# Kernel optimization log

Measured on AMD Instinct MI355X. Metric: run time of the kernel, lower is better.

The kernel has to match this reference:

```python
"""Hybrid decoder trunk: DEPTH layers of parallel head groups (Hymba-style).

Each layer:
  h = h + W_out [ MoBA(q_a,k_a,v_a) || swish(g) * HeadRMS(Retention(q_r,k_r,v_r)) ],
      where [q_a|k_a|v_a|q_r|k_r|v_r|g] = RMSNorm(h) @ W_in (one combined projection)
  h = h + SwiGLU(RMSNorm(h))
  h = h + sigmoid(RMSNorm(h) @ W_pg) * (p[i] @ W_pp)     (per-layer input embedding)
then a final RMSNorm.

Inputs: x (BATCH, SEQ, D_MODEL) f32, p (DEPTH, BATCH, SEQ, 256) f32, stacked per-layer weights.
Output: (BATCH, SEQ, D_MODEL).
"""
import jax, jax.numpy as jnp
from jax import lax

D_MODEL = 1024
BATCH = 4
SEQ = 4096
DEPTH = 2

PLE_DIM = 256
ATTN_HEAD_DIM = 64
ATTN_WIDTH = D_MODEL // 2
ATTN_HEADS = ATTN_WIDTH // ATTN_HEAD_DIM
RET_WIDTH = D_MODEL - ATTN_WIDTH
RET_HEADS = 4
RET_HEAD_DIM = RET_WIDTH // RET_HEADS
MIX_WIDTH = ATTN_WIDTH + RET_WIDTH
IN_WIDTH = 3 * ATTN_WIDTH + 4 * RET_WIDTH
SPLITS = [ATTN_WIDTH, 2 * ATTN_WIDTH, 3 * ATTN_WIDTH,
          3 * ATTN_WIDTH + RET_WIDTH, 3 * ATTN_WIDTH + 2 * RET_WIDTH,
          3 * ATTN_WIDTH + 3 * RET_WIDTH]
MOBA_BLOCK = 256
MOBA_TOPK = 3
MOBA_QCHUNK = 32
RET_CHUNK = 256
ROPE_BASE = 10000.0
D_FF = -(-8 * D_MODEL // (3 * 256)) * 256
EPS = 1e-6


def rms_norm(x, g):
    xf = x.astype(jnp.float32)
    y = xf * lax.rsqrt(jnp.mean(xf * xf, axis=-1, keepdims=True) + EPS)
    return (y * g.astype(jnp.float32)).astype(x.dtype)


def split_heads(t, n_heads):
    b, s, w = t.shape
    return t.reshape(b, s, n_heads, w // n_heads).transpose(0, 2, 1, 3)


def merge_heads(t):
    b, h, s, d = t.shape
    return t.transpose(0, 2, 1, 3).reshape(b, s, h * d)


def moba_attention(q, k, v):
    """Causal MoBA. q,k,v: (B,H,S,d), S a multiple of MOBA_BLOCK with >= MOBA_TOPK+1 blocks."""
    B, H, S, d = q.shape
    nb = S // MOBA_BLOCK
    scale = d ** -0.5
    kb = k.reshape(B, H, nb, MOBA_BLOCK, d)
    vb = v.reshape(B, H, nb, MOBA_BLOCK, d)
    k_mean = jnp.mean(kb.astype(jnp.float32), axis=3)
    gate = jnp.einsum('bhsd,bhnd->bhsn', q.astype(jnp.float32), k_mean)
    q_blk = jnp.arange(S) // MOBA_BLOCK
    past = jnp.arange(nb)[None, :] < q_blk[:, None]
    gate = jnp.where(past, gate, -jnp.inf)
    _, top_idx = lax.top_k(gate, MOBA_TOPK)
    bi = jnp.arange(B)[:, None, None, None]
    hi = jnp.arange(H)[None, :, None, None]
    n_chunks = S // MOBA_QCHUNK

    def chunk_fn(c):
        start = c * MOBA_QCHUNK
        blk = start // MOBA_BLOCK
        qc = lax.dynamic_slice_in_dim(q, start, MOBA_QCHUNK, axis=2)
        idx = lax.dynamic_slice_in_dim(top_idx, start, MOBA_QCHUNK, axis=2)
        valid = idx < blk
        kg = kb[bi, hi, idx]
        vg = vb[bi, hi, idx]
        s_sel = jnp.einsum('bhqd,bhqnkd->bhqnk', qc, kg).astype(jnp.float32) * scale
        s_sel = jnp.where(valid[..., None], s_sel, -jnp.inf)
        k_own = lax.dynamic_index_in_dim(kb, blk, axis=2, keepdims=False)
        v_own = lax.dynamic_index_in_dim(vb, blk, axis=2, keepdims=False)
        s_own = jnp.einsum('bhqd,bhkd->bhqk', qc, k_own).astype(jnp.float32) * scale
        qpos = start % MOBA_BLOCK + jnp.arange(MOBA_QCHUNK)
        kpos = jnp.arange(MOBA_BLOCK)
        s_own = jnp.where(kpos[None, :] <= qpos[:, None], s_own, -jnp.inf)
        logits = jnp.concatenate(
            [s_sel.reshape(B, H, MOBA_QCHUNK, MOBA_TOPK * MOBA_BLOCK), s_own], axis=-1)
        probs = jax.nn.softmax(logits, axis=-1)
        p_sel = probs[..., :MOBA_TOPK * MOBA_BLOCK].reshape(
            B, H, MOBA_QCHUNK, MOBA_TOPK, MOBA_BLOCK).astype(v.dtype)
        p_own = probs[..., MOBA_TOPK * MOBA_BLOCK:].astype(v.dtype)
        return (jnp.einsum('bhqnk,bhqnkd->bhqd', p_sel, vg)
                + jnp.einsum('bhqk,bhkd->bhqd', p_own, v_own))

    outs = lax.map(chunk_fn, jnp.arange(n_chunks))
    return outs.transpose(1, 2, 0, 3, 4).reshape(B, H, S, d)


def rotary(x, pos):
    """RetNet rotation (interleaved pairs). x: (B,H,S,d) f32."""
    d = x.shape[-1]
    inv = 1.0 / (ROPE_BASE ** jnp.linspace(0.0, 1.0, d // 2, dtype=jnp.float32))
    ang = pos[:, None].astype(jnp.float32) * inv[None, :]
    sin, cos = jnp.sin(ang), jnp.cos(ang)
    x1, x2 = x[..., 0::2], x[..., 1::2]
    out = jnp.stack([x1 * cos - x2 * sin, x1 * sin + x2 * cos], axis=-1)
    return out.reshape(x.shape)


def retention(q, k, v):
    """Chunkwise-recurrent multi-scale retention. q,k,v: (B,H,S,d) f32, S multiple of RET_CHUNK."""
    B, H, S, dk = q.shape
    dv = v.shape[-1]
    C = RET_CHUNK
    nc = S // C
    log_g = jnp.log1p(-jnp.exp2(-5.0 - jnp.arange(H, dtype=jnp.float32)))
    qc = q.reshape(B, H, nc, C, dk)
    kc = k.reshape(B, H, nc, C, dk)
    vc = v.reshape(B, H, nc, C, dv)
    i = jnp.arange(C, dtype=jnp.float32)
    rel = i[:, None] - i[None, :]
    dmask = jnp.where(rel[None] >= 0,
                      jnp.exp(jnp.maximum(rel, 0.0)[None] * log_g[:, None, None]), 0.0)
    scores = jnp.einsum('bhnid,bhnjd->bhnij', qc, kc) * dmask[None, :, None]
    y_inner = jnp.einsum('bhnij,bhnjv->bhniv', scores, vc)
    k_dec = jnp.exp((C - 1 - i)[None, :] * log_g[:, None])
    kv = jnp.einsum('bhnjd,bhnjv->bhndv', kc * k_dec[None, :, None, :, None], vc)
    g_chunk = jnp.exp(C * log_g)[None, :, None, None]

    def step(state, kv_n):
        return state * g_chunk + kv_n, state

    _, states = lax.scan(step, jnp.zeros((B, H, dk, dv), jnp.float32),
                         kv.transpose(2, 0, 1, 3, 4))
    states = states.transpose(1, 2, 0, 3, 4)
    q_dec = jnp.exp((i + 1.0)[None, :] * log_g[:, None])
    y_cross = jnp.einsum('bhnid,bhndv->bhniv', qc * q_dec[None, :, None, :, None], states)
    return (y_inner + y_cross).reshape(B, H, S, dv)


def hybrid_layer(h, p_i, attn_norm_g, w_in, ret_norm_g, w_out, ffn_norm_g,
                 w_ffn_in, w_ffn_out, ple_norm_g, w_ple_gate, w_ple_proj):
    B, S, _ = h.shape
    s_pad = max(-(-S // MOBA_BLOCK) * MOBA_BLOCK, (MOBA_TOPK + 1) * MOBA_BLOCK)
    u = rms_norm(h, attn_norm_g) @ w_in
    u = jnp.pad(u, ((0, 0), (0, s_pad - S), (0, 0)))
    aq, ak, av, rq, rk, rv, rg = jnp.split(u, SPLITS, axis=-1)
    a = moba_attention(split_heads(aq, ATTN_HEADS), split_heads(ak, ATTN_HEADS),
                       split_heads(av, ATTN_HEADS))
    a = merge_heads(a)
    pos = jnp.arange(s_pad)
    rqh = rotary(split_heads(rq, RET_HEADS).astype(jnp.float32), pos)
    rkh = rotary(split_heads(rk, RET_HEADS).astype(jnp.float32), pos) * (RET_HEAD_DIM ** -0.5)
    r = retention(rqh, rkh, split_heads(rv, RET_HEADS).astype(jnp.float32))
    r = r * lax.rsqrt(jnp.mean(r * r, axis=-1, keepdims=True) + EPS)
    r = r * ret_norm_g.astype(jnp.float32).reshape(1, RET_HEADS, 1, RET_HEAD_DIM)
    r = (jax.nn.silu(rg.astype(jnp.float32)) * merge_heads(r)).astype(h.dtype)
    mix = jnp.concatenate([a, r], axis=-1)[:, :S]
    h = h + mix @ w_out
    z = rms_norm(h, ffn_norm_g) @ w_ffn_in
    zg, zu = jnp.split(z, [D_FF], axis=-1)
    h = h + (jax.nn.silu(zg) * zu) @ w_ffn_out
    gate = jax.nn.sigmoid(rms_norm(h, ple_norm_g) @ w_ple_gate)
    h = h + gate * (p_i @ w_ple_proj)
    return h


def setup_inputs(seed: int = 0) -> dict:
    key = jax.random.key(seed)
    ks = jax.random.split(key, 16)
    f32 = jnp.float32

    def w(k, shape, fan_in):
        return jax.random.normal(k, shape, f32) * (fan_in ** -0.5)

    def gain(k, shape):
        return 1.0 + 0.05 * jax.random.normal(k, shape, f32)

    return {
        "x": jax.random.normal(ks[0], (BATCH, SEQ, D_MODEL), f32),
        "p": jax.random.normal(ks[1], (DEPTH, BATCH, SEQ, PLE_DIM), f32),
        "attn_norm_g": gain(ks[2], (DEPTH, D_MODEL)),
        "w_in": w(ks[3], (DEPTH, D_MODEL, IN_WIDTH), D_MODEL),
        "ret_norm_g": gain(ks[4], (DEPTH, RET_WIDTH)),
        "w_out": w(ks[5], (DEPTH, MIX_WIDTH, D_MODEL), MIX_WIDTH),
        "ffn_norm_g": gain(ks[6], (DEPTH, D_MODEL)),
        "w_ffn_in": w(ks[7], (DEPTH, D_MODEL, 2 * D_FF), D_MODEL),
        "w_ffn_out": w(ks[8], (DEPTH, D_FF, D_MODEL), D_FF),
        "ple_norm_g": gain(ks[9], (DEPTH, D_MODEL)),
        "w_ple_gate": w(ks[10], (DEPTH, D_MODEL, D_MODEL), D_MODEL),
        "w_ple_proj": w(ks[11], (DEPTH, PLE_DIM, D_MODEL), PLE_DIM),
        "final_norm_g": gain(ks[12], (D_MODEL,)),
    }


def reference(x, p, attn_norm_g, w_in, ret_norm_g, w_out, ffn_norm_g, w_ffn_in,
              w_ffn_out, ple_norm_g, w_ple_gate, w_ple_proj, final_norm_g):
    h = x
    for i in range(DEPTH):
        h = hybrid_layer(h, p[i], attn_norm_g[i], w_in[i], ret_norm_g[i], w_out[i],
                         ffn_norm_g[i], w_ffn_in[i], w_ffn_out[i], ple_norm_g[i],
                         w_ple_gate[i], w_ple_proj[i])
    return rms_norm(h, final_norm_g)
```

## Files before the change

### kernel.hip

```cpp
#include <hip/hip_runtime.h>
#include <hip/hip_cooperative_groups.h>
#include <hip/hip_bf16.h>
#include <cstdio>
#include <cstdint>
#include <cmath>
__device__ __forceinline__ int fresh_tid() { int t = threadIdx.x; asm volatile("" : "+v"(t)); return t; }
namespace pg8 {
#define PG8_LAS __attribute__((address_space(3)))
typedef unsigned short bf16_t;
typedef short bf16x8 __attribute__((ext_vector_type(8)));
typedef float f32x4 __attribute__((ext_vector_type(4)));
typedef unsigned u32x4 __attribute__((ext_vector_type(4)));
constexpr int BM = 256, BK = 64, HALF = 128, HTB = HALF * BK * 2  , STAGE_BYTES = 8 * HTB, NXCD = 8, WGM = 8;

__host__ __device__ __forceinline__ int lds_byte(int r, int c) { const int st = (r >> 4) * 2 + (c >> 5), rr = r & 15, cc = c & 31, ob = rr * 64 + cc * 2; return st * 1024 + (ob ^ (((ob >> 9) & 1) << 5)); }
__host__ __device__ __forceinline__ void stage_rc(int b, int& R, int& C) { const int st = b / 1024, sb = b % 1024, swz = sb ^ (((sb >> 9) & 1) << 5); R = (st >> 1) * 16 + swz / 64; C = (st & 1) * 32 + (swz % 64) / 2; }
__host__ __device__ __forceinline__ int perm32(int rho) { const int n = rho >> 4, i = rho & 15; return 8 * (i >> 2) + 4 * n + (i & 3); }

struct Unit { int pm, pn; };
struct Gemm { const bf16_t* A; const bf16_t* Bt; int M, N, K; };

struct StaticOrder {
    int nM, nN, nwg, G, c;
    __host__ __device__ void init(int M, int N, int G_, int c_) { nM = M / BM; nN = N / BM; nwg = nM * nN; G = G_; c = c_; }
// ... 437 lines not shown
  #define GAPB(MF,X,B) do{ MF; X[B]=EX(X[B]); X[B+1]=EX(X[B+1]); X[B+2]=EX(X[B+2]); X[B+3]=EX(X[B+3]); PIN(X); SBAR(); }while(0)
  #define VRD(i) do{ vlo[i]=vtr(vp_+(((i)>>2)*4096+((i)&3)*1024)); vhi[i]=vtr(vp_+(((i)>>2)*4096+((i)&3)*1024+512)); }while(0)
  #define KRD(G,j) do{ if(G){ kload2(kf,kp0+sl_next,j); SBAR(); } }while(0)
  #define STEP(C0,C1,P0,P1,t,GK,GV,GL) do{ const unsigned long long selm_=__ballot((qsel&(1u<<(((t)-1)>>2)))!=0u); SBAR(); \
    const lds_cptr vp_=vp0+sl_prev; \
    VRD(0); SBAR(); float sacc=(P0[0]+P0[1]); \
    GAPA(C0=__builtin_amdgcn_mfma_f32_32x32x16_bf16(kf[0],qr[0],negm,0,0,0), P0[2],P0[3],P0[4],P0[5],     pw0[0]=PKW(P0,0), pw0[1]=PKW(P0,2), pw0); \
    VRD(4); SBAR(); GAPA(C1=__builtin_amdgcn_mfma_f32_32x32x16_bf16(kf[1],qr[0],negm,0,0,0), P0[6],P0[7],P0[8],P0[9],     pw0[2]=PKW(P0,4), pw0[3]=PKW(P0,6), pw0); \
    VRD(1); SBAR(); GAPA(C0=__builtin_amdgcn_mfma_f32_32x32x16_bf16(kf[2],qr[1],C0,0,0,0),   P0[10],P0[11],P0[12],P0[13], pw1[0]=PKW(P0,8), pw1[1]=PKW(P0,10), pw1); \
    VRD(5); SBAR(); GAPA(C1=__builtin_amdgcn_mfma_f32_32x32x16_bf16(kf[3],qr[1],C1,0,0,0),   P0[14],P0[15],P1[0],P1[1],   pw1[2]=PKW(P0,12),pw1[3]=PKW(P0,14), pw1); \
    VRD(2); SBAR(); GAPA(C0=__builtin_amdgcn_mfma_f32_32x32x16_bf16(kf[4],qr[2],C0,0,0,0),   P1[2],P1[3],P1[4],P1[5],     pw2[0]=PKW(P1,0), pw2[1]=PKW(P1,2), pw2); \
    VRD(6); SBAR(); GAPA(C1=__builtin_amdgcn_mfma_f32_32x32x16_bf16(kf[5],qr[2],C1,0,0,0),   P1[6],P1[7],P1[8],P1[9],     pw2[2]=PKW(P1,4), pw2[3]=PKW(P1,6), pw2); \
    VRD(3); SBAR(); GAPA(C0=__builtin_amdgcn_mfma_f32_32x32x16_bf16(kf[6],qr[3],C0,0,0,0),   P1[10],P1[11],P1[12],P1[13], pw3[0]=PKW(P1,8), pw3[1]=PKW(P1,10), pw3); \
    VRD(7); SBAR(); GAPA(C1=__builtin_amdgcn_mfma_f32_32x32x16_bf16(kf[7],qr[3],C1,0,0,0),   P1[14],P1[15],0.f,0.f,       pw3[2]=PKW(P1,12),pw3[3]=PKW(P1,14), pw3); \
    l_reg+=__uint_as_float(selz(__float_as_uint(sacc),selm_)); \
    if(GK){DMA_K((t)+3,sl_cur);} if(GV){DMA_V((t)+1,sl_next);} \
    CMASK(C0,C1,t); \
    { float a=MX3(C0[0],C0[1],C1[0]),b=MX3(C0[2],C0[3],C1[1]); a=MX3(a,C1[2],C1[3]); \
      _Pragma("unroll") for(int r=4;r<16;r+=4){a=MX3(a,C0[r],C0[r+1]);b=MX3(b,C0[r+2],C0[r+3]);a=MX3(a,C1[r],C1[r+1]);b=MX3(b,C1[r+2],C1[r+3]);} \
      float rm=__builtin_fmaxf(a,b); { auto rr=__builtin_amdgcn_permlane32_swap(__float_as_uint(rm),__float_as_uint(rm),false,false); rm=__builtin_fmaxf(__uint_as_float(rr[0]),__uint_as_float(rr[1])); } \
      resc=false; \
      if(__builtin_expect(__any(rm>(float)THRL),0)){ const float dl=__builtin_fmaxf(rm,0.f); mhat+=dl; \
        _Pragma("unroll") for(int r=0;r<16;++r){C0[r]-=dl;C1[r]-=dl;} \
        _Pragma("unroll") for(int r=0;r<16;++r)negm[r]=-mhat; asm volatile("":"+v"(negm)); \
        const float f=__builtin_amdgcn_exp2f(-dl); l_reg*=f; if(hi==0)wsf[r32]=f; resc=true; } } \
    SBAR(); \
    GAPB(o[0]=__builtin_amdgcn_mfma_f32_32x32x16_bf16(PAF(0),VFR(0),o[0],0,0,0), C0,0); \
    GAPB(o[1]=__builtin_amdgcn_mfma_f32_32x32x16_bf16(PAF(0),VFR(4),o[1],0,0,0), C0,4); \
    KRD(GL,0); GAPB(o[0]=__builtin_amdgcn_mfma_f32_32x32x16_bf16(PAF(1),VFR(1),o[0],0,0,0), C0,8); \
    KRD(GL,1); GAPB(o[1]=__builtin_amdgcn_mfma_f32_32x32x16_bf16(PAF(1),VFR(5),o[1],0,0,0), C0,12); \
    KRD(GL,2); GAPB(o[0]=__builtin_amdgcn_mfma_f32_32x32x16_bf16(PAF(2),VFR(2),o[0],0,0,0), C1,0); \
    KRD(GL,3); GAPB(o[1]=__builtin_amdgcn_mfma_f32_32x32x16_bf16(PAF(2),VFR(6),o[1],0,0,0), C1,4); \
    GAPB(o[0]=__builtin_amdgcn_mfma_f32_32x32x16_bf16(PAF(3),VFR(3),o[0],0,0,0), C1,8); \
    GAPB(o[1]=__builtin_amdgcn_mfma_f32_32x32x16_bf16(PAF(3),VFR(7),o[1],0,0,0), C1,12); \
    }while(0)
  int t=1;
  #undef CMASK
  #define CMASK(P0,P1,t) do{}while(0)
  for(;t+5<NT;t+=2){
    STEP(pB0,pB1,pA0,pA1,t,true,true,true);     WAIT_BAR(2); RESC(); ROT();
    STEP(pA0,pA1,pB0,pB1,t+1,true,true,true);   WAIT_BAR(2); RESC(); ROT();
  }
  #undef CMASK
  #define CMASK(P0,P1,t) do{int jb_=(t)-(NT-4); if(jb_>=0)cmask(P0,P1,jb_,qrel,hi);}while(0)
  #define ENDW(tt) do{ if((tt)+3<NT){WAIT_BAR(2);} else if((tt)+2<NT){WAIT_BAR(1);} else {WAIT_BAR(0);} }while(0)
  for(;t+1<NT;t+=2){
    STEP(pB0,pB1,pA0,pA1,t,(t+3<NT),(t+1<NT),(t+1<NT));       ENDW(t);   RESC(); ROT();
    STEP(pA0,pA1,pB0,pB1,t+1,(t+4<NT),(t+2<NT),(t+2<NT));     ENDW(t+1); RESC(); ROT();
  }
  STEP(pB0,pB1,pA0,pA1,NT-1,false,false,false); RESC();
  { const unsigned long long selm_=~0ull; float sacc=pB0[0]+pB0[1]; _Pragma("unroll") for(int r=2;r<16;++r)sacc+=pB0[r]; _Pragma("unroll") for(int r=0;r<16;++r)sacc+=pB1[r]; l_reg+=sacc;
    pw0=(u32x4){PKW(pB0,0),PKW(pB0,2),PKW(pB0,4),PKW(pB0,6)};pw1=(u32x4){PKW(pB0,8),PKW(pB0,10),PKW(pB0,12),PKW(pB0,14)};pw2=(u32x4){PKW(pB1,0),PKW(pB1,2),PKW(pB1,4),PKW(pB1,6)};pw3=(u32x4){PKW(pB1,8),PKW(pB1,10),PKW(pB1,12),PKW(pB1,14)};
    SBAR(); pv(o,vb0+sl_cur,PAF(0),PAF(1),PAF(2),PAF(3)); }
  #undef PKW
  #undef PAF
  #undef VFR
  #undef PIN
  #undef MX3
  #undef GAPA
  #undef GAPB
  #undef EX
  #undef VRD
  #undef KRD
  #undef STEP
  #undef ENDW
  {auto rr=__builtin_amdgcn_permlane32_swap(__float_as_uint(l_reg),__float_as_uint(l_reg),false,false);l_reg=__uint_as_float(rr[0])+__uint_as_float(rr[1]);}
  if(hi==0)wsf[32+r32]=l_reg;asm volatile("s_waitcnt lgkmcnt(0)":::"memory");
  float rli[16];
  #pragma unroll
  for(int r=0;r<16;++r)rli[r]=__builtin_amdgcn_rcpf(wsf[32+crow(r,hi)]);
  bf16*Ow=O+(rowbase+q0+wid*QBLK)*DMO+h*D;
  { bf16*stg=(bf16*)(shm+LDS_OST)+wid*2048;
    #pragma unroll
    for(int r=0;r<16;++r){const int orow=crow(r,hi);
      #pragma unroll
      for(int d0=0;d0<2;++d0)stg[orow*64+d0*32+r32]=__float2bfloat16(o[d0][r]*rli[r]);}
    asm volatile("s_waitcnt lgkmcnt(0)":::"memory");
    #pragma unroll
    for(int i=0;i<4;++i){const int row=i*8+(lane>>3),ch=lane&7; const u32x4 v=*(const u32x4*)(stg+row*64+ch*8); ATTN_STORE16(Ow+(long)row*DMO+ch*8,v);} }
  asm volatile("s_waitcnt lgkmcnt(0)\n\ts_barrier":::"memory");
  #undef DMA_K
  #undef DMA_V
  #undef CMASK
  #undef START
  #undef RESC
  #undef ROT
}
constexpr int ATTN_LDS_BYTES=LDS_BYTES;
struct AttnTensors { const bf16* Q; const bf16* K; const bf16* V; bf16* O; const float* ksum; };
struct AttnUnit { int bh; int qb; };
struct StaticOrder {
  int vcu;
  __device__ __forceinline__ explicit StaticOrder(int grid,int block):vcu((block%8)*(grid/8)+block/8){}
  __device__ __forceinline__ bool next(int i,AttnUnit&u)const{ if(i>=2)return false; const int s=vcu&7; u.bh=vcu>>3; u.qb=(i==0)?15-s:s; return true; }
  __device__ __forceinline__ void a_ready(const AttnUnit&)const{}
  __device__ __forceinline__ void done(const AttnUnit&)const{}
};
template<class Sched,int THRL=8> __device__ __forceinline__ void attn_phase(char*lds,const AttnTensors&T,const Sched&S){
  AttnUnit u;
  for(int i=0;S.next(i,u);++i){ S.a_ready(u); attn_unit<THRL>(u.bh/NHEAD,u.bh%NHEAD,u.qb,T.Q,T.K,T.V,T.O,T.ksum,lds); S.done(u); }
}
#undef SBAR
#undef WAIT_BAR
}

namespace cg = cooperative_groups;
constexpr int NWAVES = 8;
constexpr int BATCH = 4, SEQ = 4096, D = 1024, M = BATCH * SEQ, DEPTH = 2, PLE = 256, INW = 3584, DFF = 2816;
constexpr size_t MiB = 1u << 20;
constexpr size_t WS_STATA = 1 * MiB, WS_STATB = 2 * MiB, WS_STATC = 3 * MiB;
constexpr size_t WS_ROT = 4 * MiB;
constexpr size_t WS_KSUM = 6 * MiB;
constexpr size_t WS_WIN = 8 * MiB, WS_WOUT = 15 * MiB, WS_WFFI = 17 * MiB, WS_WFFO = 28 * MiB, WS_WPG = 34 * MiB, WS_WPP = 36 * MiB;
constexpr size_t WS_PB = 37 * MiB;
constexpr size_t WS_HB = 45 * MiB;
constexpr size_t WS_U = 77 * MiB, SEG = (size_t)M * 512;
constexpr size_t WS_MIX = 189 * MiB;
constexpr size_t WS_PP = 221 * MiB;
constexpr size_t WS_END = 253 * MiB;
constexpr int PH_BYTES = 139264;
constexpr int LDS_BYTES = 147456;
constexpr int TP = 272;

#define GAS __attribute__((address_space(1)))
#define LAS __attribute__((address_space(3)))
typedef unsigned short bf16;
typedef unsigned v4u __attribute__((ext_vector_type(4)));
typedef unsigned v2u __attribute__((ext_vector_type(2)));
typedef float f32x4 __attribute__((ext_vector_type(4)));
typedef float f32x16 __attribute__((ext_vector_type(16)));
typedef short bf16x8 __attribute__((ext_vector_type(8)));
typedef short s16x4 __attribute__((ext_vector_type(4)));
__device__ __forceinline__ unsigned f2bf(float f) { unsigned u = __builtin_bit_cast(unsigned, f); return (u + 0x7fffu + ((u >> 16) & 1u)) >> 16; }
__device__ __forceinline__ unsigned pk2(float lo, float hi) { return f2bf(lo) | (f2bf(hi) << 16); }
__device__ __forceinline__ float wave_sum(float v) {
#pragma unroll
    for (int o = 1; o < 64; o <<= 1) v += __shfl_xor(v, o);
    return v;
}
__device__ __forceinline__ void transpose_item(const float* W, int K, int N, bf16* WT, const float* gain, int ffi, LAS float* scr, int item, int lane) {
    const int nblk = N / 32, kb = item / nblk, nb = item % nblk, k0 = 64 * kb, n0 = 32 * nb;
    int r0 = n0;
    if (ffi) { r0 = (n0 < DFF) ? (n0 / 128) * 256 + (n0 % 128) : ((n0 - DFF) / 128) * 256 + 128 + ((n0 - DFF) % 128); }
#pragma unroll 8
    for (int i = 0; i < 32; ++i) { const int kk = 2 * i + (lane >> 5); float w = W[(size_t)(k0 + kk) * N + n0 + (lane & 31)]; if (gain) w *= gain[k0 + kk]; scr[kk * 33 + (lane & 31)] = w; }
    asm volatile("s_waitcnt lgkmcnt(0)" ::: "memory");
    const int c = lane & 7;
#pragma unroll
    for (int j = 0; j < 4; ++j) { const int n = (lane >> 3) + 8 * j; const LAS float* s = scr + (8 * c) * 33 + n;
        v4u o; o.x = pk2(s[0 * 33], s[1 * 33]); o.y = pk2(s[2 * 33], s[3 * 33]); o.z = pk2(s[4 * 33], s[5 * 33]); o.w = pk2(s[6 * 33], s[7 * 33]);
        *(GAS v4u*)(WT + (size_t)(r0 + n) * K + k0 + 8 * c) = o; }
    asm volatile("s_waitcnt lgkmcnt(0)" ::: "memory");
}
__device__ __forceinline__ void convert_layer(const float* const* in, unsigned char* ws, int layer, LAS unsigned char* lds, int gw, int NGW, int wave, int lane) {
    LAS float* scr = (LAS float*)(lds + wave * 16384);
    const float* g_attn = in[2] + (size_t)layer * D; const float* w_in = in[3] + (size_t)layer * D * INW;
    const float* w_out = in[5] + (size_t)layer * D * D; const float* g_ffn = in[6] + (size_t)layer * D; const float* w_ffi = in[7] + (size_t)layer * D * 2 * DFF;
    const float* w_ffo = in[8] + (size_t)layer * DFF * D; const float* g_ple = in[9] + (size_t)layer * D; const float* w_pg = in[10] + (size_t)layer * D * D; const float* w_pp = in[11] + (size_t)layer * PLE * D;
    constexpr int I_IN = (D / 64) * (INW / 32), I_OUT = (D / 64) * (D / 32), I_FFI = (D / 64) * (2 * DFF / 32), I_FFO = (DFF / 64) * (D / 32), I_PG = I_OUT, I_PP = (PLE / 64) * (D / 32);
    constexpr int NITEMS = I_IN + I_OUT + I_FFI + I_FFO + I_PG + I_PP;
    for (int it = gw; it < NITEMS; it += NGW) {
        int r = it;
        if (r < I_IN) { transpose_item(w_in, D, INW, (bf16*)(ws + WS_WIN), g_attn, 0, scr, r, lane); continue; } r -= I_IN;
        if (r < I_OUT) { transpose_item(w_out, D, D, (bf16*)(ws + WS_WOUT), nullptr, 0, scr, r, lane); continue; } r -= I_OUT;
        if (r < I_FFI) { transpose_item(w_ffi, D, 2 * DFF, (bf16*)(ws + WS_WFFI), g_ffn, 1, scr, r, lane); continue; } r -= I_FFI;
        if (r < I_FFO) { transpose_item(w_ffo, DFF, D, (bf16*)(ws + WS_WFFO), nullptr, 0, scr, r, lane); continue; } r -= I_FFO;
        if (r < I_PG) { transpose_item(w_pg, D, D, (bf16*)(ws + WS_WPG), g_ple, 0, scr, r, lane); continue; } r -= I_PG;
        transpose_item(w_pp, PLE, D, (bf16*)(ws + WS_WPP), nullptr, 0, scr, r, lane);
    }
    const float* p = in[1] + (size_t)layer * M * PLE; bf16* pb = (bf16*)(ws + WS_PB);
    for (size_t e = ((size_t)gw * 64 + lane) * 8; e < (size_t)M * PLE; e += (size_t)NGW * 64 * 8) {
        const f32x4 a = *(const f32x4*)(p + e), b = *(const f32x4*)(p + e + 4);
        v4u o; o.x = pk2(a[0], a[1]); o.y = pk2(a[2], a[3]); o.z = pk2(b[0], b[1]); o.w = pk2(b[2], b[3]);
        *(v4u*)(pb + e) = o;
    }
}
__device__ __forceinline__ void stage_tile(LAS unsigned char* dst, const bf16* src, int tid) {
#pragma unroll
    for (int k = 0; k < 8; ++k) { const int c = tid + 512 * k, row = c >> 4, cc = c & 15;
        const v4u v = *(const v4u*)(src + (size_t)row * 512 + cc * 8);
        *(LAS v4u*)(dst + row * TP + cc * 16) = v; }
}
__device__ __forceinline__ bf16x8 tr_frag(LAS unsigned char* tile, int t0, int t1, int colbase, int lane) {
    const int i16 = lane & 15, g = lane >> 4;
    const int col = colbase + 16 * (g & 1) + 4 * (i16 & 3);
    const s16x4 lo = __builtin_bit_cast(s16x4, __builtin_amdgcn_ds_read_tr16_b64_v4i16((LAS s16x4*)(tile + (t0 + (i16 >> 2)) * TP + col * 2)));
    const s16x4 hi = __builtin_bit_cast(s16x4, __builtin_amdgcn_ds_read_tr16_b64_v4i16((LAS s16x4*)(tile + (t1 + (i16 >> 2)) * TP + col * 2)));
    return (bf16x8){lo[0], lo[1], lo[2], lo[3], hi[0], hi[1], hi[2], hi[3]};
}
__device__ __forceinline__ int crow(int r, int hi) { return (r & 3) + 8 * (r >> 2) + 4 * hi; }
__device__ __forceinline__ float lg_gamma(int hh) { return hh == 0 ? -0.04580368961312479f : hh == 1 ? -0.02272007650008353f : hh == 2 ? -0.011315313227834146f : -0.005646563141142063f; }

__device__ __forceinline__ void kv_unit(int unit, const bf16* RK, const bf16* RV, float* KVT, LAS unsigned char* lds, int tid, int wave, int lane) {
    const int b = unit >> 6, hh = (unit >> 4) & 3, n = unit & 15;
    if (n == 15) return;
    const size_t r0 = (size_t)b * SEQ + (size_t)n * 256;
    LAS unsigned char* tK = lds; LAS unsigned char* tV = lds + 256 * TP;
    stage_tile(tK, RK + r0 * 512 + hh * 128, tid); stage_tile(tV, RV + r0 * 512 + hh * 128, tid);
    __syncthreads();
    const int dvt = wave >> 1, dt0 = 2 * (wave & 1), g = lane >> 4, hsel = g >> 1;
    f32x16 acc[2]; acc[0] = f32x16{}; acc[1] = f32x16{};
#pragma unroll 4
    for (int ks = 0; ks < 16; ++ks) {
        const int t0 = 16 * ks + 8 * hsel;
        const bf16x8 a = tr_frag(tV, t0, t0 + 4, dvt * 32, lane);
        const bf16x8 b0 = tr_frag(tK, t0, t0 + 4, dt0 * 32, lane), b1 = tr_frag(tK, t0, t0 + 4, dt0 * 32 + 32, lane);
        acc[0] = __builtin_amdgcn_mfma_f32_32x32x16_bf16(a, b0, acc[0], 0, 0, 0);
        acc[1] = __builtin_amdgcn_mfma_f32_32x32x16_bf16(a, b1, acc[1], 0, 0, 0);
    }
    float* o = KVT + (size_t)unit * 16384;
    const int r32 = lane & 31, hi = lane >> 5;
#pragma unroll
    for (int t = 0; t < 2; ++t)
#pragma unroll
        for (int r = 0; r < 16; ++r) o[(dvt * 32 + crow(r, hi)) * 128 + (dt0 + t) * 32 + r32] = acc[t][r];
    __syncthreads();
}
__device__ __forceinline__ void ret_unit(int unit, const bf16* RQ, const bf16* RK, const bf16* RV, const bf16* RG, const float* KVT, const float* gret, bf16* MIX, LAS unsigned char* lds, int tid, int wave, int lane) {
    const int b = unit >> 6, hh = (unit >> 4) & 3, n = unit & 15;
    const size_t r0 = (size_t)b * SEQ + (size_t)n * 256;
    LAS unsigned char* tK = lds; LAS unsigned char* tV = lds + 256 * TP;
    const int r32 = lane & 31, hi = lane >> 5;
    stage_tile(tK, RK + r0 * 512 + hh * 128, tid);
    {
        const float lg = lg_gamma(hh);
        f32x4 s[8];
#pragma unroll
        for (int k = 0; k < 8; ++k) s[k] = (f32x4){0.f, 0.f, 0.f, 0.f};
        for (int m = 0; m < n; ++m) {
            const float w = __builtin_amdgcn_exp2f(256.0f * (float)(n - m) * lg);
            const f32x4* src = (const f32x4*)(KVT + (size_t)(unit - n + m) * 16384);
#pragma unroll
            for (int k = 0; k < 8; ++k) s[k] += src[tid + 512 * k] * w;
        }
#pragma unroll
        for (int k = 0; k < 8; ++k) { const int idx = tid + 512 * k, dv = idx >> 5, d4 = (idx & 31) * 4;
            v2u o; o.x = pk2(s[k][0], s[k][1]); o.y = pk2(s[k][2], s[k][3]);
            *(LAS v2u*)(tV + dv * TP + d4 * 2) = o; }
    }
    bf16x8 qf[8];
    { const bf16* qp = RQ + (r0 + 32 * wave + r32) * 512 + hh * 128 + 8 * hi;
#pragma unroll
      for (int s = 0; s < 8; ++s) qf[s] = *(const bf16x8*)(qp + 16 * s); }
    __syncthreads();
    f32x16 acc[4];
#pragma unroll
    for (int t = 0; t < 4; ++t) acc[t] = f32x16{};
#pragma unroll
    for (int t = 0; t < 4; ++t)
#pragma unroll
        for (int s = 0; s < 8; ++s) {
            const bf16x8 bs = *(const LAS bf16x8*)(tV + (t * 32 + r32) * TP + (16 * s + 8 * hi) * 2);
            acc[t] = __builtin_amdgcn_mfma_f32_32x32x16_bf16(qf[s], bs, acc[t], 0, 0, 0);
        }
    __syncthreads();
    stage_tile(tV, RV + r0 * 512 + hh * 128, tid);
    __syncthreads();
    for (int jt = 0; jt <= wave; ++jt) {
        f32x16 x = f32x16{};
#pragma unroll
        for (int s = 0; s < 8; ++s) {
            const bf16x8 ka = *(const LAS bf16x8*)(tK + (jt * 32 + r32) * TP + (16 * s + 8 * hi) * 2);
            x = __builtin_amdgcn_mfma_f32_32x32x16_bf16(ka, qf[s], x, 0, 0, 0);
        }
        if (jt == wave) {
#pragma unroll
            for (int r = 0; r < 16; ++r) if (crow(r, hi) > r32) x[r] = 0.f;
        }
        bf16x8 pf[2];
#pragma unroll
        for (int ks = 0; ks < 2; ++ks) {
            v4u w; w.x = pk2(x[8 * ks + 0], x[8 * ks + 1]); w.y = pk2(x[8 * ks + 2], x[8 * ks + 3]); w.z = pk2(x[8 * ks + 4], x[8 * ks + 5]); w.w = pk2(x[8 * ks + 6], x[8 * ks + 7]);
            pf[ks] = __builtin_bit_cast(bf16x8, w);
        }
#pragma unroll
        for (int ks = 0; ks < 2; ++ks) {
            const int t0 = jt * 32 + 16 * ks + 4 * hi;
#pragma unroll
            for (int t = 0; t < 4; ++t) {
                const bf16x8 vb = tr_frag(tV, t0, t0 + 8, t * 32, lane);
                acc[t] = __builtin_amdgcn_mfma_f32_32x32x16_bf16(pf[ks], vb, acc[t], 0, 0, 0);
            }
        }
    }
    float rs[16];
#pragma unroll
    for (int r = 0; r < 16; ++r) { float q = 0.f;
#pragma unroll
        for (int t = 0; t < 4; ++t) q += acc[t][r] * acc[t][r];
#pragma unroll
        for (int o = 1; o < 32; o <<= 1) q += __shfl_xor(q, o);
        rs[r] = 1.0f / sqrtf(q * (1.0f / 128.0f) + 1e-6f); }
#pragma unroll
    for (int t = 0; t < 4; ++t) {
        const float gn = gret[hh * 128 + t * 32 + r32];
#pragma unroll
        for (int r = 0; r < 16; ++r) {
            const size_t row = r0 + 32 * wave + crow(r, hi);
            const float gv = __uint_as_float(((unsigned)RG[row * 512 + hh * 128 + t * 32 + r32]) << 16);
            const float y = acc[t][r] * rs[r] * gn * (gv * pg8::fsigmoid(gv));
            MIX[row * 1024 + 512 + hh * 128 + t * 32 + r32] = (bf16)f2bf(y);
        }
    }
    __syncthreads();
}
constexpr int CW_BAR = 4096;
#define XB_TMO      128
#define XB_XCNT(j)  (256  + 64 * (j))
#define XB_XSUB(j)  (1280 + 64 * (j))
#define XB_XGEN(j)  (2304 + 64 * (j))
#define XB_TOP      3328
#define XB_TOPGEN   3392
#define XCD_BAR_WORDS 3456
#define XB_SPIN_CAP (1u << 18)

__device__ __forceinline__ unsigned xb_ld(unsigned* p)              { return __hip_atomic_load(p, __ATOMIC_RELAXED, __HIP_MEMORY_SCOPE_AGENT); }
__device__ __forceinline__ unsigned xb_add(unsigned* p, unsigned v) { return __hip_atomic_fetch_add(p, v, __ATOMIC_RELAXED, __HIP_MEMORY_SCOPE_AGENT); }
__device__ __forceinline__ unsigned xb_xcc_id() { return (unsigned)__builtin_amdgcn_s_getreg((3 << 11) | 20) & 0xFu; }
#define XB_SPIN(cond, bar) do { unsigned _sp = 0; while (cond) { __builtin_amdgcn_s_sleep(1); \
    if ((++_sp & 255u) == 0u) { if (xb_ld(&(bar)[XB_TMO])) break; if (_sp > XB_SPIN_CAP) { atomicAdd(&(bar)[XB_TMO], 1u); break; } } } } while (0)

struct XcdBarrier {
    unsigned* bar; unsigned x;
    volatile LAS unsigned* st;
};

__device__ __forceinline__ XcdBarrier xcd_barrier_post(unsigned* bar, volatile LAS unsigned* st) {
    XcdBarrier b; b.bar = bar; b.x = xb_xcc_id(); b.st = st;
    if (threadIdx.x == 0) (void)xb_add(&bar[XB_XCNT(b.x)], 1u);
    return b;
}
__device__ __forceinline__ void xcd_barrier_complete(unsigned* bar, unsigned x, unsigned& nloc, unsigned& nx) {
    const unsigned G = gridDim.x * gridDim.y * gridDim.z;
    unsigned sum, cnt, mine, sp = 0u;
    for (;;) {
        sum = 0u; cnt = 0u; mine = 0u;
#pragma unroll
        for (unsigned j = 0; j < 16; ++j) { const unsigned c = xb_ld(&bar[XB_XCNT(j)]); sum += c; cnt += (c > 0u) ? 1u : 0u; mine = (j == x) ? c : mine; }
        if (sum == G) break;
        __builtin_amdgcn_s_sleep(1);
        if ((++sp & 255u) == 0u) { if (xb_ld(&bar[XB_TMO])) break; if (sp > XB_SPIN_CAP) { atomicAdd(&bar[XB_TMO], 1u); break; } }
    }
    nloc = mine > 0u ? mine : 1u; nx = cnt > 0u ? cnt : 1u;
}

__device__ __forceinline__ void xcd_barrier(const XcdBarrier& b) {
    asm volatile("s_waitcnt vmcnt(0)" ::: "memory");
    __syncthreads();
    if (threadIdx.x == 0) {
        unsigned* bar = b.bar;
        __builtin_amdgcn_s_waitcnt(0);
        unsigned nloc = b.st[0], nx = b.st[1];
        if (nloc == 0u) { xcd_barrier_complete(bar, b.x, nloc, nx); b.st[0] = nloc; b.st[1] = nx; }
        const unsigned old = xb_add(&bar[XB_XSUB(b.x)], 1u);
        const unsigned gen = old / nloc;
        if (old + 1u == (gen + 1u) * nloc) {
            __builtin_amdgcn_fence(__ATOMIC_RELEASE, "agent");
            asm volatile("s_waitcnt vmcnt(0)" ::: "memory");
            const unsigned og = xb_add(&bar[XB_TOP], 1u);
            const unsigned tg = og / nx;
            if (og + 1u == (tg + 1u) * nx) xb_add(&bar[XB_TOPGEN], 1u);
            else XB_SPIN(xb_ld(&bar[XB_TOPGEN]) == tg, bar);
            __builtin_amdgcn_fence(__ATOMIC_ACQUIRE, "agent");
            xb_add(&bar[XB_XGEN(b.x)], 1u);
            asm volatile("s_waitcnt vmcnt(0)" ::: "memory");
        } else {
            XB_SPIN(xb_ld(&bar[XB_XGEN(b.x)]) == gen, bar);
            __builtin_amdgcn_fence(__ATOMIC_ACQUIRE, "agent");
            asm volatile("s_waitcnt vmcnt(0)" ::: "memory");
        }
    }
    __syncthreads();
}

#ifndef PHM
#define PHM 0xffff
#endif
#define REPM 0x0
#define SYNCREP 0
#define XSYNC1() do { XcdBarrier b_; b_.bar = (unsigned*)((GAS unsigned char*)args.ws) + CW_BAR; b_.x = xb_xcc_id(); b_.st = (volatile LAS unsigned*)(lds + PH_BYTES + 64); xcd_barrier(b_); } while (0)
#define GSYNC() do { XSYNC1(); for (int s_ = 0; s_ < SYNCREP; ++s_) XSYNC1(); } while (0)
#define NREP(bit) ((REPM & (bit)) ? 2 : 1)
struct Args { const float* in[13]; float* out; unsigned char* ws; };
#define FRESH_IDS const int tid = fresh_tid(), lane = tid & 63, wave = __builtin_amdgcn_readfirstlane(tid >> 6); (void)lane; (void)wave
#define FRESH_WS GAS unsigned char* wsg_ = (GAS unsigned char*)args.ws; asm volatile("" : "+s"(wsg_)); unsigned char* ws = (unsigned char*)wsg_; int G = gridDim.x, bx = blockIdx.x; asm volatile("" : "+s"(G), "+s"(bx))
__device__ __forceinline__ int vcu_of(int G, int bx) { return (G % 8 == 0) ? (bx % 8) * (G / 8) + bx / 8 : bx; }
__global__ void __launch_bounds__(NWAVES * 64, 2) hymba_fwd(Args args) {
    extern __shared__ __attribute__((aligned(16))) unsigned char lds_raw[];
    LAS unsigned char* lds = (LAS unsigned char*)lds_raw;
    cg::grid_group grid = cg::this_grid();
    { const int t0_ = threadIdx.x; if (t0_ < 64) ((LAS unsigned*)(lds + PH_BYTES))[t0_] = 0u; __syncthreads();
      (void)xcd_barrier_post((unsigned*)((GAS unsigned char*)args.ws) + CW_BAR, (volatile LAS unsigned*)(lds + PH_BYTES + 64)); }

    {
        FRESH_IDS; FRESH_WS; const int gw = vcu_of(G, bx) * NWAVES + wave, NGW = G * NWAVES;
        for (int rep_ = 0; rep_ < NREP(1); ++rep_) convert_layer(args.in, ws, 0, lds, gw, NGW, wave, lane);
        float* rot = (float*)(ws + WS_ROT);
        for (int e = gw * 64 + lane; e < SEQ * 64; e += NGW * 64) {
            const int pos = e >> 6, i = e & 63;
            const float inv = 1.0f / __builtin_amdgcn_exp2f(13.287712379549449f * ((float)i * (1.0f / 63.0f)));
            const float ang = (float)pos * inv;
            double rev = (double)ang * 0.15915494309189535; rev -= __builtin_floor(rev);
            const float rf = (float)rev;
            rot[2 * e] = __builtin_amdgcn_cosf(rf); rot[2 * e + 1] = __builtin_amdgcn_sinf(rf);
        }
        const float* x = args.in[0]; bf16* HBIN = (bf16*)args.out; float* statA = (float*)(ws + WS_STATA);
        for (int m = gw; m < M; m += NGW) {
            const GAS f32x4* xr = (const GAS f32x4*)(x + (size_t)m * D) + lane;
            f32x4 v[4]; float s = 0.f;
#pragma unroll
            for (int j = 0; j < 4; ++j) { v[j] = xr[64 * j]; s += (v[j].x * v[j].x + v[j].y * v[j].y) + (v[j].z * v[j].z + v[j].w * v[j].w); }
            s = wave_sum(s);
            GAS v2u* o8 = (GAS v2u*)(HBIN + (size_t)m * D) + lane;
#pragma unroll
            for (int j = 0; j < 4; ++j) { v2u o; o.x = pk2(v[j].x, v[j].y); o.y = pk2(v[j].z, v[j].w); o8[64 * j] = o; }
            if (lane < 16) statA[(size_t)m * 16 + lane] = (lane == 0) ? s : 0.f;
        }
    }
    __syncthreads();
    grid.sync();

#pragma unroll 1
    for (int layer = 0; layer < DEPTH; ++layer) {
        for (int rep_ = 0; rep_ < NREP(2); ++rep_) {
            FRESH_WS;
            pg8::Gemm g{(const bf16*)args.out, (const bf16*)(ws + WS_WIN), M, INW, D}; pg8::StaticOrder S; S.init(M, INW, G, bx);
            pg8::EpiIn E{(bf16*)(ws + WS_U), (const float*)(ws + WS_STATA), (const float*)(ws + WS_ROT), (float*)(ws + WS_KSUM)};
            pg8::gemm_phase<pg8::EpiIn, pg8::StaticOrder, true, true>(lds, g, S, E);
        }
        GSYNC();
        for (int rep_ = 0; rep_ < NREP(4); ++rep_) {
            FRESH_IDS; FRESH_WS; bf16* U = (bf16*)(ws + WS_U);
            for (int unit = vcu_of(G, bx); unit < 256; unit += G) kv_unit(unit, U + 4 * SEG, U + 5 * SEG, (float*)(ws + WS_PP), lds, tid, wave, lane);
        }
        GSYNC();
        for (int rep_ = 0; rep_ < NREP(8); ++rep_) {
            FRESH_IDS; FRESH_WS; bf16* U = (bf16*)(ws + WS_U);
            for (int unit = vcu_of(G, bx); unit < 256; unit += G)
                ret_unit(unit, U + 3 * SEG, U + 4 * SEG, U + 5 * SEG, U + 6 * SEG, (const float*)(ws + WS_PP), args.in[4] + (size_t)layer * 512, (bf16*)(ws + WS_MIX), lds, tid, wave, lane);
        }
        for (int rep_ = 0; rep_ < NREP(16); ++rep_) {
            FRESH_WS; bf16* U = (bf16*)(ws + WS_U);
            const attn_body::AttnTensors AT{(const attn_body::bf16*)U, (const attn_body::bf16*)(U + SEG), (const attn_body::bf16*)(U + 2 * SEG), (attn_body::bf16*)(ws + WS_MIX), (const float*)(ws + WS_KSUM)};
            const attn_body::StaticOrder S(G, bx);
            attn_body::attn_phase<attn_body::StaticOrder>((char*)lds_raw, AT, S);
        }
        GSYNC();
        if (PHM & 32) {
            FRESH_WS;
            pg8::Gemm g{(const bf16*)(ws + WS_MIX), (const bf16*)(ws + WS_WOUT), M, D, D}; pg8::StaticOrder S; S.init(M, D, G, bx);
            pg8::EpiRes<0> E{(const bf16*)args.out, (bf16*)(ws + WS_HB), (float*)(ws + WS_STATB), nullptr, nullptr};
            pg8::gemm_phase<pg8::EpiRes<0>, pg8::StaticOrder, true, true>(lds, g, S, E);
        }
        GSYNC();
        for (int rep_ = 0; rep_ < NREP(64); ++rep_) {
            FRESH_WS;
            pg8::Gemm g{(const bf16*)(ws + WS_HB), (const bf16*)(ws + WS_WFFI), M, 2 * DFF, D}; pg8::StaticOrder S; S.init(M, 2 * DFF, G, bx);
            pg8::EpiAct E{(bf16*)(ws + WS_U), (const float*)(ws + WS_STATB)};
            pg8::gemm_phase<pg8::EpiAct, pg8::StaticOrder, true, true>(lds, g, S, E);
        }
        for (int rep_ = 0; rep_ < NREP(256); ++rep_) {
            FRESH_WS;
            const bool split = (G == 256);
            if (!split || bx >= 128) {
            pg8::Gemm g{(const bf16*)(ws + WS_PB), (const bf16*)(ws + WS_WPP), M, D, PLE}; pg8::StaticOrder S; S.init(M, D, split ? 128 : G, split ? bx - 128 : bx);
            pg8::EpiPlain E{(bf16*)(ws + WS_PP), D};
            pg8::gemm_phase<pg8::EpiPlain, pg8::StaticOrder, true, true>(lds, g, S, E);
            }
        }
        GSYNC();
        if (PHM & 128) {
            FRESH_WS;
            pg8::Gemm g{(const bf16*)(ws + WS_U), (const bf16*)(ws + WS_WFFO), M, D, DFF}; pg8::StaticOrder S; S.init(M, D, G, bx);
            pg8::EpiRes<0> E{(const bf16*)(ws + WS_HB), (bf16*)args.out + (size_t)M * D, (float*)(ws + WS_STATC), nullptr, nullptr};
            pg8::gemm_phase<pg8::EpiRes<0>, pg8::StaticOrder, true, true>(lds, g, S, E);
        }
        GSYNC();
        if (PHM & 512) {
            FRESH_WS;
            pg8::Gemm g{(const bf16*)args.out + (size_t)M * D, (const bf16*)(ws + WS_WPG), M, D, D}; pg8::StaticOrder S; S.init(M, D, G, bx);
            pg8::EpiRes<1> E{(const bf16*)args.out + (size_t)M * D, (layer == DEPTH - 1) ? (bf16*)(ws + WS_MIX) : (bf16*)args.out, (float*)(ws + WS_STATA), (const float*)(ws + WS_STATC), (const bf16*)(ws + WS_PP)};
            pg8::gemm_phase<pg8::EpiRes<1>, pg8::StaticOrder, true, true>(lds, g, S, E);
        }
        GSYNC();
        if ((PHM & 1) && layer + 1 < DEPTH) {
            FRESH_IDS; FRESH_WS; const int gw = vcu_of(G, bx) * NWAVES + wave, NGW = G * NWAVES;
            for (int rep_ = 0; rep_ < NREP(1); ++rep_) convert_layer(args.in, ws, layer + 1, lds, gw, NGW, wave, lane);
            __syncthreads(); GSYNC();
        }
    }
    {
        FRESH_IDS; FRESH_WS; const int gw = vcu_of(G, bx) * NWAVES + wave, NGW = G * NWAVES;
        const float* gf = args.in[12]; float* out = args.out; const float* statA = (const float*)(ws + WS_STATA); const bf16* H3 = (const bf16*)(ws + WS_MIX);
        for (int m = gw; m < M; m += NGW) {
            const float rstd = pg8::row_rstd(statA, m);
            const v4u* hr = (const v4u*)(H3 + (size_t)m * D) + lane * 2; const f32x4* gr = (const f32x4*)gf + lane * 4; GAS f32x4* xr = (GAS f32x4*)(out + (size_t)m * D) + lane * 4;
#pragma unroll
            for (int j = 0; j < 2; ++j) { const v4u w = hr[j];
                f32x4 a, b; a[0] = __uint_as_float(w[0] << 16); a[1] = __uint_as_float(w[0] & 0xffff0000u); a[2] = __uint_as_float(w[1] << 16); a[3] = __uint_as_float(w[1] & 0xffff0000u);
                b[0] = __uint_as_float(w[2] << 16); b[1] = __uint_as_float(w[2] & 0xffff0000u); b[2] = __uint_as_float(w[3] << 16); b[3] = __uint_as_float(w[3] & 0xffff0000u);
                xr[2 * j] = a * rstd * gr[2 * j]; xr[2 * j + 1] = b * rstd * gr[2 * j + 1]; }
        }
    }
}

extern "C" void kernel_launch(void* const* d_in, const int* in_sizes, int n_in, void* d_out, int out_size, void* d_ws, size_t ws_size, hipStream_t stream) {
    static int grid = 0;
    if (grid == 0) {
        if (n_in != 13 || out_size != M * D || ws_size < WS_END) { fprintf(stderr, "kernel_launch: unexpected shapes (n_in %d, out %d, ws %zu)\n", n_in, out_size, ws_size); grid = -1; return; }
        int dev = 0, cus = 0, per_cu = 0;
        (void)hipGetDevice(&dev); (void)hipDeviceGetAttribute(&cus, hipDeviceAttributeMultiprocessorCount, dev);
        if (hipFuncSetAttribute((const void*)hymba_fwd, hipFuncAttributeMaxDynamicSharedMemorySize, LDS_BYTES) != hipSuccess) { fprintf(stderr, "kernel_launch: hipFuncSetAttribute failed\n"); grid = -1; return; }
        (void)hipOccupancyMaxActiveBlocksPerMultiprocessor(&per_cu, (const void*)hymba_fwd, NWAVES * 64, LDS_BYTES);
        (void)hipGetLastError();
        if (per_cu < 1) per_cu = 1;
        grid = cus;
        if (grid <= 0) grid = 256;
    }
    if (grid < 0) return;
    if (hipMemsetAsync(d_ws, 0, 65536, stream) != hipSuccess) { fprintf(stderr, "kernel_launch: hipMemsetAsync failed\n"); return; }
    Args a{};
    for (int i = 0; i < 13; ++i) a.in[i] = (const float*)d_in[i];
    a.out = (float*)d_out; a.ws = (unsigned char*)d_ws;
    void* kargs[] = {&a};
    hipError_t e = hipLaunchCooperativeKernel((const void*)hymba_fwd, dim3(grid), dim3(NWAVES * 64), kargs, LDS_BYTES, stream);
    if (e != hipSuccess) fprintf(stderr, "kernel_launch: cooperative launch failed: %s (grid %d)\n", hipGetErrorString(e), grid);
}
```

Baseline: 1.540 ms.

## Split per-layer weight conversion and overlap it with existing phases

After: 1.525 ms. About the same (-1.0%).

```diff
diff --git a/kernel.hip b/kernel.hip
--- a/kernel.hip
+++ b/kernel.hip
@@ -613,14 +613,15 @@
         *(GAS v4u*)(WT + (size_t)(r0 + n) * K + k0 + 8 * c) = o; }
     asm volatile("s_waitcnt lgkmcnt(0)" ::: "memory");
 }
-__device__ __forceinline__ void convert_layer(const float* const* in, unsigned char* ws, int layer, LAS unsigned char* lds, int gw, int NGW, int wave, int lane) {
+__device__ __forceinline__ void convert_layer(const float* const* in, unsigned char* ws, int layer, int part, LAS unsigned char* lds, int gw, int NGW, int wave, int lane) {
     LAS float* scr = (LAS float*)(lds + wave * 16384);
     const float* g_attn = in[2] + (size_t)layer * D; const float* w_in = in[3] + (size_t)layer * D * INW;
     const float* w_out = in[5] + (size_t)layer * D * D; const float* g_ffn = in[6] + (size_t)layer * D; const float* w_ffi = in[7] + (size_t)layer * D * 2 * DFF;
     const float* w_ffo = in[8] + (size_t)layer * DFF * D; const float* g_ple = in[9] + (size_t)layer * D; const float* w_pg = in[10] + (size_t)layer * D * D; const float* w_pp = in[11] + (size_t)layer * PLE * D;
     constexpr int I_IN = (D / 64) * (INW / 32), I_OUT = (D / 64) * (D / 32), I_FFI = (D / 64) * (2 * DFF / 32), I_FFO = (DFF / 64) * (D / 32), I_PG = I_OUT, I_PP = (PLE / 64) * (D / 32);
     constexpr int NITEMS = I_IN + I_OUT + I_FFI + I_FFO + I_PG + I_PP;
-    for (int it = gw; it < NITEMS; it += NGW) {
+    if (part == 0) { for (int it = gw; it < I_IN; it += NGW) transpose_item(w_in, D, INW, (bf16*)(ws + WS_WIN), g_attn, 0, scr, it, lane); return; }
+    for (int it = I_IN + gw; it < NITEMS; it += NGW) {
         int r = it;
         if (r < I_IN) { transpose_item(w_in, D, INW, (bf16*)(ws + WS_WIN), g_attn, 0, scr, r, lane); continue; } r -= I_IN;
         if (r < I_OUT) { transpose_item(w_out, D, D, (bf16*)(ws + WS_WOUT), nullptr, 0, scr, r, lane); continue; } r -= I_OUT;
@@ -688,11 +689,20 @@
         f32x4 s[8];
 #pragma unroll
         for (int k = 0; k < 8; ++k) s[k] = (f32x4){0.f, 0.f, 0.f, 0.f};
-        for (int m = 0; m < n; ++m) {
-            const float w = __builtin_amdgcn_exp2f(256.0f * (float)(n - m) * lg);
-            const f32x4* src = (const f32x4*)(KVT + (size_t)(unit - n + m) * 16384);
-#pragma unroll
-            for (int k = 0; k < 8; ++k) s[k] += src[tid + 512 * k] * w;
+        for (int m0 = 0; m0 < n; m0 += 3) {
+            f32x4 v[3][8]; float w[3];
+#pragma unroll
+            for (int j = 0; j < 3; ++j) {
+                const int m = m0 + j, mm = m < n ? m : n - 1;
+                w[j] = m < n ? __builtin_amdgcn_exp2f(256.0f * (float)(n - m) * lg) : 0.f;
+                const f32x4* src = (const f32x4*)(KVT + (size_t)(unit - n + mm) * 16384);
+#pragma unroll
+                for (int k = 0; k < 8; ++k) v[j][k] = src[tid + 512 * k];
+            }
+#pragma unroll
+            for (int j = 0; j < 3; ++j)
+#pragma unroll
+                for (int k = 0; k < 8; ++k) s[k] += v[j][k] * w[j];
         }
 #pragma unroll
         for (int k = 0; k < 8; ++k) { const int idx = tid + 512 * k, dv = idx >> 5, d4 = (idx & 31) * 4;
@@ -849,13 +859,12 @@
 __global__ void __launch_bounds__(NWAVES * 64, 2) hymba_fwd(Args args) {
     extern __shared__ __attribute__((aligned(16))) unsigned char lds_raw[];
     LAS unsigned char* lds = (LAS unsigned char*)lds_raw;
-    cg::grid_group grid = cg::this_grid();
     { const int t0_ = threadIdx.x; if (t0_ < 64) ((LAS unsigned*)(lds + PH_BYTES))[t0_] = 0u; __syncthreads();
       (void)xcd_barrier_post((unsigned*)((GAS unsigned char*)args.ws) + CW_BAR, (volatile LAS unsigned*)(lds + PH_BYTES + 64)); }
 
     {
         FRESH_IDS; FRESH_WS; const int gw = vcu_of(G, bx) * NWAVES + wave, NGW = G * NWAVES;
-        for (int rep_ = 0; rep_ < NREP(1); ++rep_) convert_layer(args.in, ws, 0, lds, gw, NGW, wave, lane);
+        for (int rep_ = 0; rep_ < NREP(1); ++rep_) convert_layer(args.in, ws, 0, 0, lds, gw, NGW, wave, lane);
         float* rot = (float*)(ws + WS_ROT);
         for (int e = gw * 64 + lane; e < SEQ * 64; e += NGW * 64) {
             const int pos = e >> 6, i = e & 63;
@@ -879,7 +888,7 @@
         }
     }
     __syncthreads();
-    grid.sync();
+    GSYNC();
 
 #pragma unroll 1
     for (int layer = 0; layer < DEPTH; ++layer) {
@@ -889,6 +898,11 @@
             pg8::EpiIn E{(bf16*)(ws + WS_U), (const float*)(ws + WS_STATA), (const float*)(ws + WS_ROT), (float*)(ws + WS_KSUM)};
             pg8::gemm_phase<pg8::EpiIn, pg8::StaticOrder, true, true>(lds, g, S, E);
         }
+        {
+            FRESH_IDS; FRESH_WS; const bool split = (G == 256);
+            if (!split || bx >= 128) { const int c = split ? bx - 128 : vcu_of(G, bx), n = split ? 128 : G; convert_layer(args.in, ws, layer, 1, lds, c * NWAVES + wave, n * NWAVES, wave, lane); }
+            __syncthreads();
+        }
         GSYNC();
         for (int rep_ = 0; rep_ < NREP(4); ++rep_) {
             FRESH_IDS; FRESH_WS; bf16* U = (bf16*)(ws + WS_U);
@@ -907,7 +921,7 @@
             attn_body::attn_phase<attn_body::StaticOrder>((char*)lds_raw, AT, S);
         }
         GSYNC();
-        if (PHM & 32) {
+        for (int rep_ = 0; rep_ < NREP(32); ++rep_) {
             FRESH_WS;
             pg8::Gemm g{(const bf16*)(ws + WS_MIX), (const bf16*)(ws + WS_WOUT), M, D, D}; pg8::StaticOrder S; S.init(M, D, G, bx);
             pg8::EpiRes<0> E{(const bf16*)args.out, (bf16*)(ws + WS_HB), (float*)(ws + WS_STATB), nullptr, nullptr};
@@ -929,26 +943,26 @@
             pg8::gemm_phase<pg8::EpiPlain, pg8::StaticOrder, true, true>(lds, g, S, E);
             }
         }
+        if (layer + 1 < DEPTH) {
+            FRESH_IDS; FRESH_WS; const bool split = (G == 256);
+            if (!split || bx >= 128) { const int c = split ? bx - 128 : vcu_of(G, bx), n = split ? 128 : G; convert_layer(args.in, ws, layer + 1, 0, lds, c * NWAVES + wave, n * NWAVES, wave, lane); }
+            __syncthreads();
+        }
         GSYNC();
-        if (PHM & 128) {
+        for (int rep_ = 0; rep_ < NREP(128); ++rep_) {
             FRESH_WS;
             pg8::Gemm g{(const bf16*)(ws + WS_U), (const bf16*)(ws + WS_WFFO), M, D, DFF}; pg8::StaticOrder S; S.init(M, D, G, bx);
             pg8::EpiRes<0> E{(const bf16*)(ws + WS_HB), (bf16*)args.out + (size_t)M * D, (float*)(ws + WS_STATC), nullptr, nullptr};
             pg8::gemm_phase<pg8::EpiRes<0>, pg8::StaticOrder, true, true>(lds, g, S, E);
         }
         GSYNC();
-        if (PHM & 512) {
+        for (int rep_ = 0; rep_ < NREP(512); ++rep_) {
             FRESH_WS;
             pg8::Gemm g{(const bf16*)args.out + (size_t)M * D, (const bf16*)(ws + WS_WPG), M, D, D}; pg8::StaticOrder S; S.init(M, D, G, bx);
             pg8::EpiRes<1> E{(const bf16*)args.out + (size_t)M * D, (layer == DEPTH - 1) ? (bf16*)(ws + WS_MIX) : (bf16*)args.out, (float*)(ws + WS_STATA), (const float*)(ws + WS_STATC), (const bf16*)(ws + WS_PP)};
             pg8::gemm_phase<pg8::EpiRes<1>, pg8::StaticOrder, true, true>(lds, g, S, E);
         }
         GSYNC();
-        if ((PHM & 1) && layer + 1 < DEPTH) {
-            FRESH_IDS; FRESH_WS; const int gw = vcu_of(G, bx) * NWAVES + wave, NGW = G * NWAVES;
-            for (int rep_ = 0; rep_ < NREP(1); ++rep_) convert_layer(args.in, ws, layer + 1, lds, gw, NGW, wave, lane);
-            __syncthreads(); GSYNC();
-        }
     }
     {
         FRESH_IDS; FRESH_WS; const int gw = vcu_of(G, bx) * NWAVES + wave, NGW = G * NWAVES;
```
